# Kernel tuning notes

Measured on AMD Instinct MI355X. Metric: run time of the kernel, lower is better.

## Reference

```python
import math
import jax
import jax.numpy as jnp
from jax import lax
import numpy as np

D_MODEL = 1024
BATCH = 4
SEQ = 8192
DEPTH = 2

GRID_W = 64
CTX_LEN = 256

MLA_HEADS = 8
MLA_NOPE = 64
MLA_ROPE = 32
MLA_V = 64
MLA_Q_RANK = 384
MLA_KV_RANK = 256
MLA_WIDTH = MLA_HEADS * MLA_V
ROPE_BASE = 10000.0
Q_BLOCK = 128

SSD_HEADS = 8
SSD_HEAD_DIM = 64
SSD_WIDTH = SSD_HEADS * SSD_HEAD_DIM
SSD_GROUPS = 2
SSD_STATE = 64
SSD_CONV = 3
SSD_CHUNK = 128
SSD_CONV_DIM = SSD_WIDTH + 2 * SSD_GROUPS * SSD_STATE

MIX_SPLITS = (MLA_Q_RANK, MLA_KV_RANK, MLA_ROPE, MLA_WIDTH, SSD_WIDTH, SSD_CONV_DIM, 2 * SSD_HEADS)
MIX_IN = sum(MIX_SPLITS)
MIX_OUT = MLA_WIDTH + SSD_WIDTH

POOL_WINDOWS = (2, 4, 8, 16)
POOL_GROUPS = len(POOL_WINDOWS)
POOL_WIDTH = D_MODEL
POOL_GROUP_DIM = POOL_WIDTH // POOL_GROUPS

RMS_EPS = 1e-6


def _rmsnorm(x, w):
    xf = x.astype(jnp.float32)
    y = xf * lax.rsqrt(jnp.mean(xf * xf, axis=-1, keepdims=True) + RMS_EPS)
    return (y * w.astype(jnp.float32)).astype(x.dtype)


def _split(t, sizes):
    idx = np.cumsum(sizes)[:-1].tolist()
    return jnp.split(t, idx, axis=-1)


def _ident(t):
    return t


def _flip(t):
    return jnp.flip(t, axis=1)


def _axial_rope_tables(n):
    rows = n // GRID_W
    row = jnp.repeat(jnp.arange(rows, dtype=jnp.float32), GRID_W)
    col = jnp.tile(jnp.arange(GRID_W, dtype=jnp.float32), rows)
    axis_dim = MLA_ROPE // 2
    inv_freq = 1.0 / (ROPE_BASE ** (jnp.arange(0, axis_dim, 2, dtype=jnp.float32) / axis_dim))
    ang = jnp.concatenate([row[:, None] * inv_freq, col[:, None] * inv_freq], axis=-1)
    return jnp.cos(ang), jnp.sin(ang)


def _rope(t, cos, sin):
    half = t.shape[-1] // 2
    t1, t2 = t[..., :half], t[..., half:]
    out = jnp.concatenate([t1 * cos - t2 * sin, t2 * cos + t1 * sin], axis=-1)
    return out.astype(t.dtype)


def _mla_q(q_a, q_norm, w_uq):
    b, n, _ = q_a.shape
    q = (_rmsnorm(q_a, q_norm) @ w_uq).reshape(b, n, MLA_HEADS, MLA_NOPE + MLA_ROPE)
    return q[..., :MLA_NOPE], q[..., MLA_NOPE:]


def _mla_kv(kv_a, kv_norm, w_ukv):
    b, n, _ = kv_a.shape
    kv = (_rmsnorm(kv_a, kv_norm) @ w_ukv).reshape(b, n, MLA_HEADS, MLA_NOPE + MLA_V)
    return kv[..., :MLA_NOPE], kv[..., MLA_NOPE:]


def _block_attention(q_nope, q_pe, k_nope, k_pe, v):
    b, n, H, _ = q_nope.shape
    nb = n // Q_BLOCK
    scale = (MLA_NOPE + MLA_ROPE) ** -0.5

    def one_block(args):
        qn, qp = args
        s = jnp.einsum("bqhd,bkhd->bhqk", qn, k_nope) + jnp.einsum("bqhr,bkr->bhqk", qp, k_pe)
        p = jax.nn.softmax(s.astype(jnp.float32) * scale, axis=-1).astype(v.dtype)
        return jnp.einsum("bhqk,bkhd->bqhd", p, v)

    qn_b = q_nope.reshape(b, nb, Q_BLOCK, H, MLA_NOPE).transpose(1, 0, 2, 3, 4)
    qp_b = q_pe.reshape(b, nb, Q_BLOCK, H, MLA_ROPE).transpose(1, 0, 2, 3, 4)
    out = lax.map(one_block, (qn_b, qp_b))
    return out.transpose(1, 0, 2, 3, 4).reshape(b, n, H * MLA_V)


def _centred_dwconv(u, w, bias):
    n = u.shape[1]
    pad = SSD_CONV // 2
    up = jnp.pad(u, ((0, 0), (pad, pad), (0, 0)))
    out = bias
    for k in range(SSD_CONV):
        out = out + up[:, k:k + n] * w[k]
    return out


def _ssd_inputs(xbc, dt_raw, conv_w, conv_b, dt_bias):
    b, n, _ = xbc.shape
    u = jax.nn.silu(_centred_dwconv(xbc, conv_w, conv_b))
    xs, bs, cs = _split(u, (SSD_WIDTH, SSD_GROUPS * SSD_STATE, SSD_GROUPS * SSD_STATE))
    dt = jax.nn.softplus(dt_raw.astype(jnp.float32).reshape(b, n, 2, SSD_HEADS) + dt_bias.astype(jnp.float32))
    return (xs.reshape(b, n, SSD_HEADS, SSD_HEAD_DIM),
            bs.reshape(b, n, SSD_GROUPS, SSD_STATE),
            cs.reshape(b, n, SSD_GROUPS, SSD_STATE),
            dt)


def _segsum(a_cs):
    T = a_cs.shape[-1]
    diff = a_cs[..., :, None] - a_cs[..., None, :]
    return jnp.where(jnp.tril(jnp.ones((T, T), dtype=bool)), diff, -jnp.inf)


def _ssd_prepare(x, dt, A, B):
    b, L, H, P = x.shape
    G, N = B.shape[2], B.shape[3]
    R = H // G
    nc = L // SSD_CHUNK
    xd = (x.astype(jnp.float32) * dt[..., None]).reshape(b, nc, SSD_CHUNK, G, R, P)
    a = (dt * A).reshape(b, nc, SSD_CHUNK, G, R).transpose(0, 3, 4, 1, 2)
    a_cs = jnp.cumsum(a, axis=-1)
    bc = B.astype(jnp.float32).reshape(b, nc, SSD_CHUNK, G, N)
    return xd, a_cs, bc


def _ssd_pass_states(xd, a_cs, bc, h0):
    decay_to_end = jnp.exp(a_cs[..., -1:] - a_cs)
    states = jnp.einsum("bcsgn,bgrcs,bcsgrp->cbgrpn", bc, decay_to_end, xd)
    chunk_decay = jnp.exp(a_cs[..., -1]).transpose(3, 0, 1, 2)

    def step(h, inp):
        s, dec = inp
        return h * dec[..., None, None] + s, h

    return lax.scan(step, h0, (states, chunk_decay))


def _ssd_final_state(x, dt, A, B, h0):
    xd, a_cs, bc = _ssd_prepare(x, dt, A, B)
    h_final, _ = _ssd_pass_states(xd, a_cs, bc, h0)
    return h_final


def _ssd_scan(x, dt, A, B, C, h0):
    xd, a_cs, bc = _ssd_prepare(x, dt, A, B)
    h_final, h_in = _ssd_pass_states(xd, a_cs, bc, h0)
    b, nc = xd.shape[0], xd.shape[1]
    cc = C.astype(jnp.float32).reshape(b, nc, SSD_CHUNK, C.shape[2], C.shape[3])
    l_mat = jnp.exp(_segsum(a_cs))
    cb = jnp.einsum("bclgn,bcsgn->bgcls", cc, bc)
    y_diag = jnp.einsum("bgcls,bgrcls,bcsgrp->bclgrp", cb, l_mat, xd)
    y_off = jnp.einsum("bclgn,cbgrpn,bgrcl->bclgrp", cc, h_in, jnp.exp(a_cs))
    return (y_diag + y_off).reshape(x.shape), h_final


def _merge_branches(attn, gate_a, y_ssd, z, ssd_norm, w_out):
    b, n, _ = attn.shape
    y = y_ssd.reshape(b, n, SSD_WIDTH) * jax.nn.silu(z.astype(jnp.float32))
    ssd_out = _rmsnorm(y, ssd_norm).astype(attn.dtype)
    return jnp.concatenate([attn * jax.nn.silu(gate_a), ssd_out], axis=-1) @ w_out


def _mixing_sublayer(h_lat, h_ctx, need_ctx_out, cos, sin, w_in, q_norm, w_uq, kv_norm, w_ukv,
                     conv_w, conv_b, a_log, dt_bias, d_skip, ssd_norm, w_out):
    q_a_l, kv_a_l, kpe_l, ga_l, z_l, xbc_l, dtr_l = _split(h_lat @ w_in, MIX_SPLITS)
    q_a_c, kv_a_c, kpe_c, ga_c, z_c, xbc_c, dtr_c = _split(h_ctx @ w_in, MIX_SPLITS)

    kn_c, v_c = _mla_kv(kv_a_c, kv_norm, w_ukv)
    kn_l, v_l = _mla_kv(kv_a_l, kv_norm, w_ukv)
    qn_l, qp_l = _mla_q(q_a_l, q_norm, w_uq)
    qp_l = _rope(qp_l, cos[:, None, :], sin[:, None, :])
    kpe_l = _rope(kpe_l, cos, sin)
    attn_l = _block_attention(qn_l, qp_l,
                              jnp.concatenate([kn_c, kn_l], axis=1),
                              jnp.concatenate([kpe_c, kpe_l], axis=1),
                              jnp.concatenate([v_c, v_l], axis=1))

    xs_l, b_l, c_l, dt_l = _ssd_inputs(xbc_l, dtr_l, conv_w, conv_b, dt_bias)
    xs_c, b_c, c_c, dt_c = _ssd_inputs(xbc_c, dtr_c, conv_w, conv_b, dt_bias)
    bsz = h_lat.shape[0]
    h0 = jnp.zeros((bsz, SSD_GROUPS, SSD_HEADS // SSD_GROUPS, SSD_HEAD_DIM, SSD_STATE), jnp.float32)
    y_l, y_c = [], []
    for d in range(2):
        fl = _flip if d == 1 else _ident
        A = -jnp.exp(a_log[d].astype(jnp.float32))
        skip = d_skip[d].astype(jnp.float32)[:, None]
        if need_ctx_out:
            yc, hc = _ssd_scan(fl(xs_c), fl(dt_c[:, :, d]), A, fl(b_c), fl(c_c), h0)
            y_c.append(fl(yc) + skip * xs_c)
        else:
            hc = _ssd_final_state(fl(xs_c), fl(dt_c[:, :, d]), A, fl(b_c), h0)
        yl, _ = _ssd_scan(fl(xs_l), fl(dt_l[:, :, d]), A, fl(b_l), fl(c_l), hc)
        y_l.append(fl(yl) + skip * xs_l)

    out_l = _merge_branches(attn_l, ga_l, y_l[0] + y_l[1], z_l, ssd_norm, w_out)
    if not need_ctx_out:
        return out_l, None
    qn_c, qp_c = _mla_q(q_a_c, q_norm, w_uq)
    attn_c = _block_attention(qn_c, qp_c, kn_c, kpe_c, v_c)
    out_c = _merge_branches(attn_c, ga_c, y_c[0] + y_c[1], z_c, ssd_norm, w_out)
    return out_l, out_c


def _multiscale_pool(u, lin, scale):
    b, n, _ = u.shape
    uf = u.astype(jnp.float32).reshape(b, n, POOL_GROUPS, POOL_GROUP_DIM)
    csum = jnp.pad(jnp.cumsum(uf, axis=1), ((0, 0), (1, 0), (0, 0), (0, 0)))
    t = jnp.arange(n)
    diffs = []
    for g, w in enumerate(POOL_WINDOWS):
        lo = jnp.maximum(t - w // 2, 0)
        hi = jnp.minimum(t + (w - w // 2 - 1), n - 1)
        cg = csum[:, :, g]
        mean = (cg[:, hi + 1] - cg[:, lo]) / (hi - lo + 1).astype(jnp.float32)[:, None]
        diffs.append(mean - uf[:, :, g])
    m = jnp.stack(diffs, axis=2).astype(u.dtype)
    y = jnp.einsum("bngc,gcd->bngd", m, lin).reshape(b, n, POOL_WIDTH)
    return y * scale


def _pool_sublayer(h, w_in, pool_lin, pool_scale, w_out):
    u, g = _split(h @ w_in, (POOL_WIDTH, POOL_WIDTH))
    return (_multiscale_pool(u, pool_lin, pool_scale) * jax.nn.silu(g)) @ w_out


def setup_inputs(seed: int = 0) -> dict:
    key = jax.random.key(seed)
    keys = list(jax.random.split(key, 32))
    f32 = jnp.float32
    ne, no = (DEPTH + 1) // 2, DEPTH // 2

    def nrm(k, shape, scale):
        return jax.random.normal(k, shape, f32) * scale

    def gain(k, shape):
        return 1.0 + 0.02 * jax.random.normal(k, shape, f32)

    dt0 = jnp.exp(jax.random.uniform(keys[14], (ne, 2, SSD_HEADS), f32, math.log(1e-3), math.log(1e-1)))
    return {
        "x": nrm(keys[0], (BATCH, SEQ, D_MODEL), 1.0),
        "c": nrm(keys[1], (BATCH, D_MODEL), 1.0),
        "ctx": nrm(keys[2], (BATCH, CTX_LEN, D_MODEL), 1.0),
        "c_ctx": nrm(keys[3], (D_MODEL,), 1.0),
        "mod_w": nrm(keys[4], (DEPTH, D_MODEL, 3 * D_MODEL), D_MODEL ** -0.5),
        "mod_b": nrm(keys[5], (DEPTH, 3 * D_MODEL), 0.02),
        "norm_w": gain(keys[6], (DEPTH, D_MODEL)),
        "w_in_mix": nrm(keys[7], (ne, D_MODEL, MIX_IN), D_MODEL ** -0.5),
        "q_norm": gain(keys[8], (ne, MLA_Q_RANK)),
# ... rest of the reference not shown
```

## Files before the change

### kernel.hip

```cpp
#include <hip/hip_runtime.h>
#include <cstdint>
#include <cstdio>

typedef unsigned short bf16_t;
#define LAS __attribute__((address_space(3)))
__device__ __forceinline__ float bf2f(bf16_t v) { return __uint_as_float(((unsigned)v) << 16); }
typedef float f32x2_c __attribute__((ext_vector_type(2))); typedef __bf16 bf16x2_c __attribute__((ext_vector_type(2)));
__device__ __forceinline__ unsigned pk2f(float lo, float hi) { f32x2_c v = {lo, hi}; return __builtin_bit_cast(unsigned, __builtin_convertvector(v, bf16x2_c)); }
__device__ __forceinline__ bf16_t f2bf(float f) { return (bf16_t)(pk2f(f, 0.f) & 0xffffu); }
__device__ __forceinline__ float siluf(float x) { return x * __builtin_amdgcn_rcpf(1.f + __expf(-x)); }
__device__ __forceinline__ float softplusf(float x) { return fmaxf(x, 0.f) + log1pf(__expf(-fabsf(x))); }

constexpr int NB = 4, SEQ = 8192, DM = 1024, CTXL = 256, NKEY = SEQ + CTXL;
constexpr int ML = NB * SEQ, MC = NB * CTXL, MT = ML + MC;
constexpr int PN = 2560;
constexpr int C_QA = 0, C_KVA = 384, C_KPE = 640, C_GA = 672, C_Z = 1184, C_XBC = 1696, C_DT = 2464;
constexpr float RMS_EPS = 1e-6f;
constexpr float QSCALE = 0.10206207261596575f * 1.4426950408889634f;
constexpr int NT = 512;

constexpr size_t MiB = 1u << 20;
constexpr size_t WS_CTL = 0, CTL_ZERO_BYTES = 128 * 1024;
constexpr size_t WS_MODV = 1 * MiB;
constexpr size_t WS_COS = 3 * MiB, WS_SIN = 3 * MiB + 512 * 1024;
// ... 328 lines not shown
            __builtin_amdgcn_fence(__ATOMIC_ACQUIRE, "agent");
        }
        asm volatile("s_waitcnt vmcnt(0) lgkmcnt(0)" ::: "memory"); __builtin_amdgcn_s_barrier(); asm volatile("" ::: "memory");
        if (lane < 32) { const unsigned* slot = xbuf + (size_t)(gpm * BM + row) * 4; float tot = 0.f;
#pragma unroll
            for (int t = 0; t < 4; ++t) tot += __uint_as_float(__hip_atomic_load(slot + t, __ATOMIC_RELAXED, __HIP_MEMORY_SCOPE_AGENT));
            S[row] = rsqrtf(tot * (1.f / 1024.f) + eps); }
        asm volatile("s_waitcnt lgkmcnt(0)" ::: "memory"); __builtin_amdgcn_s_barrier(); asm volatile("" ::: "memory");
    }
};
typedef _Float16 h16x4 __attribute__((ext_vector_type(4)));
struct EpiResNorm { static constexpr bool PERM = false, AFTER_DRAIN = true;
    const float* res; const float* gate; _Float16* X1; bf16_t* Hn; const float* nw; const float* modn; PanelRms st; int rows_per_batch; int pad;
    __device__ __forceinline__ void operator()(const f32x4 (&)[2][2][4][2], const Unit&, int, int, int, int) const {}
    __device__ __forceinline__ void fused(f32x4 (&acc)[2][2][4][2], const Unit& u, int wr, int wc, int fr, int fq, PG8_LAS unsigned char* lds, int wid, int lane) const {
        typedef unsigned u32x2v __attribute__((ext_vector_type(2)));
        const PG8_LAS float* S = (const PG8_LAS float*)(lds + 8192);
        const int grow0 = (u.pm + st.pm_off) * BM, col0 = u.pn * BM + wc * 32 + 4 * fq; const int b = grow0 / rows_per_batch;
#pragma unroll
        for (int bj = 0; bj < 2; ++bj)
#pragma unroll
            for (int n = 0; n < 2; ++n) { const f32x4 gv = *(const f32x4*)(gate + b * 3072 + 2048 + col0 + bj * HALF + n * 16);
#pragma unroll
                for (int ai = 0; ai < 2; ++ai)
#pragma unroll
                    for (int m = 0; m < 4; ++m) acc[ai][bj][m][n] *= gv; }
#pragma unroll
        for (int ai = 0; ai < 2; ++ai)
#pragma unroll
            for (int m = 0; m < 4; ++m) { const size_t off = (size_t)(grow0 + ai * HALF + wr * 64 + m * 16 + fr) * 1024 + col0;
#pragma unroll
                for (int bj = 0; bj < 2; ++bj)
#pragma unroll
                    for (int n = 0; n < 2; ++n) acc[ai][bj][m][n] += __builtin_nontemporal_load((const f32x4*)(res + off + bj * HALF + n * 16));
                asm volatile("" : "+v"(acc[ai][0][m][0]), "+v"(acc[ai][0][m][1]), "+v"(acc[ai][1][m][0]), "+v"(acc[ai][1][m][1]));
                if (m == 3) asm volatile("" ::: "memory"); }
        f32x4 gn[2][2], shn[2][2];
#pragma unroll
        for (int bj = 0; bj < 2; ++bj)
#pragma unroll
            for (int n = 0; n < 2; ++n) { const int c = col0 + bj * HALF + n * 16;
                gn[bj][n] = *(const f32x4*)(nw + c) * (*(const f32x4*)(modn + b * 3072 + 1024 + c) + 1.f); shn[bj][n] = *(const f32x4*)(modn + b * 3072 + c); }
        st.publish(acc, u, wr, wc, fr, fq, lds, wid, lane);
#pragma unroll
        for (int ai = 0; ai < 2; ++ai)
#pragma unroll
            for (int m = 0; m < 4; ++m) { const size_t off = (size_t)(grow0 + ai * HALF + wr * 64 + m * 16 + fr) * 1024 + col0;
#pragma unroll
                for (int bj = 0; bj < 2; ++bj)
#pragma unroll
                    for (int n = 0; n < 2; ++n) *(h16x4*)(X1 + off + bj * HALF + n * 16) = __builtin_convertvector(acc[ai][bj][m][n], h16x4); }
        st.collect(u, lds, wid, lane);
#pragma unroll
        for (int ai = 0; ai < 2; ++ai)
#pragma unroll
            for (int m = 0; m < 4; ++m) { const int r = ai * HALF + wr * 64 + m * 16 + fr; const float rstd = S[r]; const size_t off = (size_t)(grow0 + r) * 1024 + col0;
#pragma unroll
                for (int bj = 0; bj < 2; ++bj)
#pragma unroll
                    for (int n = 0; n < 2; ++n) { const f32x4 x1 = acc[ai][bj][m][n];
                        const f32x4 o = x1 * rstd * gn[bj][n] + shn[bj][n];
                        u32x2v pk; pk.x = cvt_pk_bf16(o[0], o[1]); pk.y = cvt_pk_bf16(o[2], o[3]);
                        *(u32x2v*)(Hn + off + bj * HALF + n * 16) = pk; }
                asm volatile("" ::: "memory"); }
    }
};
struct EpiResFinal { static constexpr bool PERM = false, AFTER_DRAIN = true;
    const _Float16* res; const float* gate; float* out; const float* fw; PanelRms st; int rows_per_batch; int pad;
    __device__ __forceinline__ void operator()(const f32x4 (&)[2][2][4][2], const Unit&, int, int, int, int) const {}
    __device__ __forceinline__ void fused(f32x4 (&acc)[2][2][4][2], const Unit& u, int wr, int wc, int fr, int fq, PG8_LAS unsigned char* lds, int wid, int lane) const {
        const PG8_LAS float* S = (const PG8_LAS float*)(lds + 8192);
        const int grow0 = (u.pm + st.pm_off) * BM, col0 = u.pn * BM + wc * 32 + 4 * fq; const int b = grow0 / rows_per_batch;
#pragma unroll
        for (int bj = 0; bj < 2; ++bj)
#pragma unroll
            for (int n = 0; n < 2; ++n) { const f32x4 gv = *(const f32x4*)(gate + b * 3072 + 2048 + col0 + bj * HALF + n * 16);
#pragma unroll
                for (int ai = 0; ai < 2; ++ai)
#pragma unroll
                    for (int m = 0; m < 4; ++m) acc[ai][bj][m][n] *= gv; }
#pragma unroll
        for (int ai = 0; ai < 2; ++ai)
#pragma unroll
            for (int m = 0; m < 4; ++m) { const size_t off = (size_t)(grow0 + ai * HALF + wr * 64 + m * 16 + fr) * 1024 + col0;
#pragma unroll
                for (int bj = 0; bj < 2; ++bj)
#pragma unroll
                    for (int n = 0; n < 2; ++n) acc[ai][bj][m][n] += __builtin_convertvector(__builtin_nontemporal_load((const h16x4*)(res + off + bj * HALF + n * 16)), f32x4);
                asm volatile("" : "+v"(acc[ai][0][m][0]), "+v"(acc[ai][0][m][1]), "+v"(acc[ai][1][m][0]), "+v"(acc[ai][1][m][1]));
                if (m == 3) asm volatile("" ::: "memory"); }
        f32x4 fwv[2][2];
#pragma unroll
        for (int bj = 0; bj < 2; ++bj)
#pragma unroll
            for (int n = 0; n < 2; ++n) fwv[bj][n] = *(const f32x4*)(fw + col0 + bj * HALF + n * 16);
        st.run(acc, u, wr, wc, fr, fq, lds, wid, lane);
#pragma unroll
        for (int ai = 0; ai < 2; ++ai)
#pragma unroll
            for (int m = 0; m < 4; ++m) { const int r = ai * HALF + wr * 64 + m * 16 + fr; const float rstd = S[r]; const size_t off = (size_t)(grow0 + r) * 1024 + col0;
#pragma unroll
                for (int bj = 0; bj < 2; ++bj)
#pragma unroll
                    for (int n = 0; n < 2; ++n) __builtin_nontemporal_store(acc[ai][bj][m][n] * rstd * fwv[bj][n], (f32x4*)(out + off + bj * HALF + n * 16));
                asm volatile("" ::: "memory"); }
    }
};
template <class Epi, class Sched, bool ALIGN_EPI = false, bool SP2 = false>
__device__ __forceinline__ void gemm_phase(PG8_LAS unsigned char* lds, const Gemm g, const Sched& S, const Epi& E) {
    int tid_ = TIDX; asm volatile("" : "+v"(tid_));
    const int tid = tid_, wid = __builtin_amdgcn_readfirstlane(tid >> 6), lane = tid & 63, wr = wid >> 2, wc = wid & 3, fr = lane & 15, fq = lane >> 4;
    const int K = g.K, nt = K / BK;
    unsigned voffA[2], voffB[2];
#pragma unroll
    for (int i = 0; i < 2; ++i) { int R, C; stage_rc(tid * 16 + i * 8192, R, C); const int Rb = Epi::PERM ? ((R & ~31) + perm32(R & 31)) : R;
        voffA[i] = (unsigned)(R * g.lda + C) * 2u; voffB[i] = (unsigned)(Rb * K + C) * 2u; }
    const unsigned kstep = (unsigned)(BK * 2);
    const unsigned hsA = (unsigned)HALF * g.lda * 2u, hsB = (unsigned)HALF * K * 2u;
    const unsigned tsA = 2 * hsA, tsB = 2 * hsB, apo = (unsigned)g.a_pn_off * 2u;
    const unsigned ldsw = (unsigned)wid * 1024u;
    const int aoff = lds_byte(wr * 64 + fr, fq * 8), boff = lds_byte(wc * 32 + fr, fq * 8);
#define PG8_SA(b, h) (((b) * 2 + (h)) * HTB)
#define PG8_SB(b, h) ((4 + (b) * 2 + (h)) * HTB)
#define PG8_STAGEX(rs, bufoff, goff, voff) do { _Pragma("unroll") for (int _i = 0; _i < 2; ++_i) \
        __builtin_amdgcn_raw_ptr_buffer_load_lds((rs), (PG8_LAS void*)(lds + (bufoff) + ldsw + _i * 8192), 16, (int)(voff)[_i], (int)(goff), 0, 0); } while (0)
#define PG8_STAGEA(bufoff, goff, voff) PG8_STAGEX(rsA, bufoff, goff, voff)
#define PG8_STAGEB(bufoff, goff, voff) PG8_STAGEX(rsB, bufoff, goff, voff)
#define PG8_LDA(dst, b, h) do { _Pragma("unroll") for (int m = 0; m < 4; ++m) _Pragma("unroll") for (int k = 0; k < 2; ++k) dst[m][k] = *(const PG8_LAS bf16x8*)(lds + PG8_SA(b, h) + aoff + m * 2048 + k * 1024); } while (0)
#define PG8_LDB(dst, b, h) do { _Pragma("unroll") for (int n = 0; n < 2; ++n) _Pragma("unroll") for (int k = 0; k < 2; ++k) dst[n][k] = *(const PG8_LAS bf16x8*)(lds + PG8_SB(b, h) + boff + n * 2048 + k * 1024); } while (0)
#define PG8_MMA(ai, bj, At, Bt) do { __builtin_amdgcn_s_setprio(1); _Pragma("unroll") for (int m = 0; m < 4; ++m) _Pragma("unroll") for (int n = 0; n < 2; ++n) _Pragma("unroll") for (int k = 0; k < 2; ++k) \
        acc[ai][bj][m][n] = __builtin_amdgcn_mfma_f32_16x16x32_bf16(Bt[n][k], At[m][k], acc[ai][bj][m][n], 0, 0, 0); __builtin_amdgcn_s_setprio(0); } while (0)
#define PG8_WAIT_V(n) asm volatile("s_waitcnt vmcnt(" #n ")" ::: "memory")
#define PG8_WAIT_L(n) asm volatile("s_waitcnt lgkmcnt(" #n ")" ::: "memory")
#define PG8_BAR __builtin_amdgcn_s_barrier()
#define PG8_SCHED __builtin_amdgcn_sched_barrier(0)
    Unit cur, nxt; int ui = 0;
    if (!S.next(0, cur)) return;
// ... 232 lines not shown
    pv_mma(o, vf, pa0, pa1, pa2, pa3); partialSM<VAR, false>(pB0, pB1, m_reg, negm, alB);
    AT_RESC(alB);
    AT_WAITBAR(1);
    if (j + 3 < NTL) AT_DMA(j + 3);
    vfrag_issue(vf, vb0 + (j & 3) * SLOT_B);
    AT_SBAR(); AT_QKT(pA0, pA1, j + 1);
    finishSM<VAR>(pB0, pB1, alB, l_reg, pa0, pa1, pa2, pa3); AT_SBAR();
    pv_mma(o, vf, pa0, pa1, pa2, pa3); partialSM<VAR, false>(pA0, pA1, m_reg, negm, alA);
    AT_RESC(alA);
    if (j + 3 < NTL) AT_WAITBAR(1); else AT_WAITBAR(0);
  }
  vfrag_issue(vf, vb0 + ((NTL - 2) & 3) * SLOT_B);
  AT_SBAR(); AT_QKT(pB0, pB1, NTL - 1);
  finishSM<VAR>(pA0, pA1, alA, l_reg, pa0, pa1, pa2, pa3); AT_SBAR();
  pv_mma(o, vf, pa0, pa1, pa2, pa3); partialSM<VAR, false>(pB0, pB1, m_reg, negm, alB);
  AT_RESC(alB);
  finishSM<VAR>(pB0, pB1, alB, l_reg, pa0, pa1, pa2, pa3); AT_SBAR();
  pv_d0(o, vb0 + ((NTL - 1) & 3) * SLOT_B, pa0, pa1, pa2, pa3);
  if (hi == 0) li_l[r32] = l_reg; asm volatile("s_waitcnt lgkmcnt(0)" ::: "memory");
  float rli[16];
#pragma unroll
  for (int r = 0; r < 16; ++r) rli[r] = __builtin_amdgcn_rcpf(li_l[crow(r, hi)]);
#pragma unroll
  for (int r = 0; r < 16; ++r) { const int orow = wid * QBLK + crow(r, hi);
#pragma unroll
    for (int d0 = 0; d0 < 2; ++d0) { if (VAR != 0 && seq >= 0) continue; const float ga = bf2f(GA[(long)orow * ga_pitch + d0 * 32 + r32]);
      Ob[(long)orow * o_pitch + d0 * 32 + r32] = f2bf(o[d0][r] * rli[r] * (ga * __builtin_amdgcn_rcpf(1.f + __expf(-ga)))); } }
  asm volatile("s_waitcnt vmcnt(0) lgkmcnt(0)" ::: "memory"); __builtin_amdgcn_s_barrier();
#undef AT_DMA
#undef AT_WAITBAR
#undef AT_QKT
#undef AT_RESC
}
#undef AT_KSWZ
#undef AT_SBAR
}


namespace ssd {
using attn::bf16x8; using attn::s16x4; using attn::f32x16; using attn::u32x4;
constexpr int LC = 128, NCH = 66;
constexpr int L_X = 0, L_B = 65536, L_C = 81920, L_CS = 98304, L_DT = L_CS + 4096, L_SC = L_DT + 4096;
constexpr float LOG2E = 1.4426950408889634f;
__device__ __forceinline__ int rimg(int row, int c) { return row * 128 + ((c ^ (row & 7)) << 4); }
__device__ __forceinline__ int chunk_row(int b, int c) { return c < 2 ? ML + b * CTXL + c * LC : b * SEQ + (c - 2) * LC; }
__device__ __forceinline__ float bfbits2f(short v) { return __uint_as_float(((unsigned)(unsigned short)v) << 16); }
template <bool STEP3> __device__ __forceinline__ float load_chunk(const bf16_t* __restrict__ U, const float* __restrict__ DTS, const float* __restrict__ a_log, int rowbase, int g, char* lds) {
    int tid_ = TIDX; asm volatile("" : "+v"(tid_)); const int tid = tid_;
    constexpr int NLD = STEP3 ? 12 : 10, NB2 = NLD / 2;
#pragma unroll
    for (int hb = 0; hb < 2; ++hb) {
        bf16x8 stg[NB2];
#pragma unroll
        for (int q = 0; q < NB2; ++q) { const int it = hb * NB2 + q; const int i = tid + it * NT;
            if (it < 8) { const int s = i >> 5, cc = i & 31; stg[q] = *(const bf16x8*)(U + (size_t)(rowbase + s) * 768 + g * 256 + cc * 8); }
            else if (it < 10) { const int j = i - 4096, s = j >> 3, c = j & 7; stg[q] = *(const bf16x8*)(U + (size_t)(rowbase + s) * 768 + 512 + g * 64 + c * 8); }
            else { const int j = i - 5120, s = j >> 3, c = j & 7; stg[q] = *(const bf16x8*)(U + (size_t)(rowbase + s) * 768 + 640 + g * 64 + c * 8); } }
#pragma unroll
        for (int q = 0; q < NB2; ++q) { const int it = hb * NB2 + q; const int i = tid + it * NT;
            if (it < 8) { const int s = i >> 5, cc = i & 31, hh = cc >> 3, c8 = (cc & 7) * 8; *(bf16x8*)(lds + L_X + hh * 16384 + attn::v_st(s, c8)) = stg[q]; }
            else if (it < 10) { const int j = i - 4096, s = j >> 3, c = j & 7; *(bf16x8*)(lds + L_B + (STEP3 ? rimg(s, c) : attn::v_st(s, c * 8))) = stg[q]; }
            else { const int j = i - 5120, s = j >> 3, c = j & 7; *(bf16x8*)(lds + L_C + rimg(s, c)) = stg[q]; } }
    }
    const int w = tid >> 6, lane = tid & 63, d = w >> 2, hh = w & 3, h = g * 4 + hh;
    const float A2 = -__expf(a_log[d * 8 + h]) * LOG2E;
    const int s0 = d ? 127 - lane : lane, s1 = d ? 63 - lane : 64 + lane;
// ... 108 lines not shown
                    SSD_SBAR();
                    attn::pv_one<0>(t0, vbx + st * 8192, pa0, pa1, pa2, pa3); attn::pv_one<1>(t1, vbx + st * 8192, pa0, pa1, pa2, pa3);
                }
            }
            y0 += t0; y1 += t1;
        }
#pragma unroll
        for (int r = 0; r < 16; ++r) { bf16_t* yr = Y + (size_t)(rowbase + 32 * lt + attn::crow(r, hi)) * 512 + h * 64 + r32; yr[0] = f2bf(y0[r]); yr[32] = f2bf(y1[r]); }
    }
    __syncthreads();
#undef SSD_HLOAD
}
#undef SSD_PK
#undef SSD_SBAR
}

struct Ptrs {
    const float *x, *c, *ctx, *c_ctx, *mod_w, *mod_b, *norm_w, *w_in_mix, *q_norm, *w_uq, *kv_norm, *w_ukv, *conv_w, *conv_b, *a_log, *dt_bias, *d_skip, *ssd_norm,
        *w_out_mix, *w_in_pool, *pool_lin, *pool_scale, *w_out_pool, *final_norm;
    float* out; char* ws;
};


__device__ __forceinline__ unsigned pk2(float lo, float hi) { return (unsigned)f2bf(lo) | ((unsigned)f2bf(hi) << 16); }
typedef unsigned v4u __attribute__((ext_vector_type(4)));
__device__ __forceinline__ void tr_item(const float* W, int ldw, int Nsrc, int K, bf16_t* WT, int row_off, const float* kscale, int ks_off, const float* nscale, float gscale,
                                        LAS float* scr, int item, int nblk, int lane) {
    const int kb = item / nblk, nb = item % nblk, k0 = 64 * kb, n0 = 32 * nb;
    const int n4 = n0 + 4 * (lane & 7); const bool nin = n4 < Nsrc;
    f32x4 ns = {gscale, gscale, gscale, gscale};
    if (nscale && nin) { const f32x4 t = *(const f32x4*)(nscale + n4); ns = t * gscale; }
#pragma unroll
    for (int i = 0; i < 8; ++i) { const int kk = 8 * i + (lane >> 3);
        f32x4 w = nin ? __builtin_nontemporal_load((const f32x4*)(W + (size_t)(k0 + kk) * ldw + n4)) : (f32x4){0.f, 0.f, 0.f, 0.f};
        if (kscale && (k0 + kk) >= ks_off) w = w * kscale[k0 + kk - ks_off];
        w = w * ns;
        LAS float* d = scr + kk * 33 + 4 * (lane & 7); d[0] = w[0]; d[1] = w[1]; d[2] = w[2]; d[3] = w[3]; }
    asm volatile("s_waitcnt lgkmcnt(0)" ::: "memory");
    const int c = lane & 7;
#pragma unroll
    for (int j = 0; j < 4; ++j) { const int n = (lane >> 3) + 8 * j; const LAS float* sp = scr + (8 * c) * 33 + n;
        v4u o; o.x = pk2(sp[0 * 33], sp[1 * 33]); o.y = pk2(sp[2 * 33], sp[3 * 33]); o.z = pk2(sp[4 * 33], sp[5 * 33]); o.w = pk2(sp[6 * 33], sp[7 * 33]);
        *(v4u*)(WT + (size_t)(row_off + n0 + n) * K + k0 + 8 * c) = o; }
    asm volatile("s_waitcnt lgkmcnt(0)" ::: "memory");
}
__device__ __forceinline__ void ph_weights(const Ptrs& P, LAS unsigned char* L) {
    const int lane = TIDX & 63, wv = TIDX >> 6;
    LAS float* scr = (LAS float*)(L + wv * 16384);
    const int gw = blockIdx.x * (NT / 64) + wv, NGW = gridDim.x * (NT / 64);
    constexpr int I1 = 16 * 80, I2 = 6 * 24, I3 = 4 * 32, I4 = 16 * 32, I5 = 16 * 64, I6 = 4 * 32, I7 = 16 * 32;
    for (int it = gw; it < I1 + I2 + I3 + I4 + I5 + I6 + I7; it += NGW) {
        int r = it;
        if (r < I1) { tr_item(P.w_in_mix, 2480, 2480, 1024, (bf16_t*)(P.ws + WS_WT1), 0, nullptr, 0, nullptr, 1.f, scr, r, 80, lane); continue; } r -= I1;
        if (r < I2) { tr_item(P.w_uq, 768, 768, 384, (bf16_t*)(P.ws + WS_WTQ), 0, P.q_norm, 0, nullptr, QSCALE, scr, r, 24, lane); continue; } r -= I2;
        if (r < I3) { tr_item(P.w_ukv, 1024, 1024, 256, (bf16_t*)(P.ws + WS_WTKV), 0, P.kv_norm, 0, nullptr, 1.f, scr, r, 32, lane); continue; } r -= I3;
        if (r < I4) { tr_item(P.w_out_mix, 1024, 1024, 1024, (bf16_t*)(P.ws + WS_WTO), 0, P.ssd_norm, 512, nullptr, 1.f, scr, r, 32, lane); continue; } r -= I4;
        if (r < I5) { tr_item(P.w_in_pool, 2048, 2048, 1024, (bf16_t*)(P.ws + WS_WTP), 0, nullptr, 0, nullptr, 1.f, scr, r, 64, lane); continue; } r -= I5;
        if (r < I6) { const int g = r / 32; tr_item(P.pool_lin + (size_t)g * 65536, 256, 256, 256, (bf16_t*)(P.ws + WS_WTL), g * 256, nullptr, 0, P.pool_scale + g * 256, 1.f, scr, r % 32, 8, lane); continue; } r -= I6;
        tr_item(P.w_out_pool, 1024, 1024, 1024, (bf16_t*)(P.ws + WS_WTOP), 0, nullptr, 0, nullptr, 1.f, scr, r, 32, lane);
    }
}

__device__ __forceinline__ void ph_modvec(const Ptrs& P, LAS unsigned char* L) {
    float* modv = (float*)(P.ws + WS_MODV);
    LAS float* sv = (LAS float*)L;
    LAS float* red = (LAS float*)(L + 20480);
    const int tid = TIDX;
    for (int i = tid; i < 5 * 1024; i += NT) { const int v = i >> 10, k = i & 1023; sv[i] = siluf(v < 4 ? P.c[v * 1024 + k] : P.c_ctx[k]); }
    __syncthreads();
    for (int it = blockIdx.x; it < 2 * 128; it += gridDim.x) {
        const int layer = it >> 7, col0 = (it & 127) * 24;
        if (tid < 384) { const int c4 = tid % 6, kg = tid / 6;
            const float* wp = P.mod_w + ((size_t)layer * 1024 + kg * 16) * 3072 + col0 + c4 * 4;
            f32x4 w[16];
#pragma unroll
            for (int r = 0; r < 16; ++r) w[r] = __builtin_nontemporal_load((const f32x4*)(wp + (size_t)r * 3072));
            f32x4 acc[5];
#pragma unroll
            for (int v = 0; v < 5; ++v) acc[v] = (f32x4){0.f, 0.f, 0.f, 0.f};
#pragma unroll
            for (int r = 0; r < 16; ++r)
#pragma unroll
                for (int v = 0; v < 5; ++v) acc[v] += w[r] * sv[v * 1024 + kg * 16 + r];
#pragma unroll
            for (int v = 0; v < 5; ++v) { LAS float* d = red + (kg * 5 + v) * 24 + c4 * 4; d[0] = acc[v][0]; d[1] = acc[v][1]; d[2] = acc[v][2]; d[3] = acc[v][3]; }
        }
        __syncthreads();
        if (tid < 120) { const int v = tid / 24, cc = tid % 24; float a = 0.f;
#pragma unroll 8
            for (int kg = 0; kg < 64; ++kg) a += red[(kg * 5 + v) * 24 + cc];
            modv[(layer * 5 + v) * 3072 + col0 + cc] = a + P.mod_b[layer * 3072 + col0 + cc]; }
        __syncthreads();
    }
    float* COS = (float*)(P.ws + WS_COS); float* SIN = (float*)(P.ws + WS_SIN);
    GSTRIDE(idx, SEQ * 16) {
        int t = (int)(idx / 16), j = (int)(idx % 16);
        float pos = (float)(j < 8 ? t / 64 : t % 64);
        float invf = 1.0f / powf(10000.0f, (float)(2 * (j & 7)) / 16.0f);
        float ang = pos * invf;
        COS[idx] = cosf(ang); SIN[idx] = sinf(ang);
    }
}
template <bool HAS_CTX> __device__ __forceinline__ void ph_norm_mod(const float* xl, const float* ctx, int nrows, const float* norm_w, const float* modv, bf16_t* H) {
    const int tid = TIDX, lane = tid & 63, gw = blockIdx.x * (NT / 64) + (tid >> 6), NGW = gridDim.x * (NT / 64);
    f32x4 nw[4];
#pragma unroll
    for (int j = 0; j < 4; ++j) nw[j] = *(const f32x4*)(norm_w + 4 * lane + 256 * j);
#define NM_SRC(r) ((!HAS_CTX || (r) < ML) ? xl + (size_t)(r) * DM : ctx + (size_t)((r) - ML) * DM)
    int vc = -1; f32x4 scv[4], shv[4];
    for (int row = 2 * gw; row < nrows; row += 2 * NGW) {
        f32x4 xv[2][4];
#pragma unroll
        for (int q = 0; q < 2; ++q) { const float* src = NM_SRC(row + q);
#pragma unroll
            for (int j = 0; j < 4; ++j) xv[q][j] = __builtin_nontemporal_load((const f32x4*)(src + 4 * lane + 256 * j)); }
        { const int v = (!HAS_CTX || row < ML) ? row / SEQ : 4;
          if (v != vc) { vc = v;
#pragma unroll
              for (int j = 0; j < 4; ++j) { const int k = 4 * lane + 256 * j; shv[j] = *(const f32x4*)(modv + v * 3072 + k); scv[j] = *(const f32x4*)(modv + v * 3072 + 1024 + k) + 1.f; } } }
#pragma unroll
        for (int q = 0; q < 2; ++q) { const int r = row + q; float ss = 0.f;
#pragma unroll
            for (int j = 0; j < 4; ++j) ss += (xv[q][j].x * xv[q][j].x + xv[q][j].y * xv[q][j].y) + (xv[q][j].z * xv[q][j].z + xv[q][j].w * xv[q][j].w);
            ss = wave_sum(ss);
            const float rstd = rsqrtf(ss * (1.f / DM) + RMS_EPS);
#pragma unroll
            for (int j = 0; j < 4; ++j) { const int k = 4 * lane + 256 * j;
                const f32x4 o = xv[q][j] * rstd * nw[j] * scv[j] + shv[j];
                uint2 w; w.x = pk2f(o.x, o.y); w.y = pk2f(o.z, o.w);
                *(uint2*)(H + (size_t)r * DM + k) = w; } }
    }
#undef NM_SRC
}
template <int RT, class Epi>
__device__ __forceinline__ void ph_gemm(const bf16_t* A, int lda, const float* W, int ldw, int M, int N, int K, const float* kscale, int ks_off, const Epi& E) {
    const int ncb = (N + NT - 1) / NT, nitems = ncb * (M / RT);
    for (int it = blockIdx.x; it < nitems; it += gridDim.x) {
        const int cb = it % ncb, rg = it / ncb; const int col = cb * NT + TIDX, row0 = rg * RT;
        float acc[RT];
#pragma unroll
        for (int r = 0; r < RT; ++r) acc[r] = 0.f;
        if (col < N) {
            for (int k = 0; k < K; ++k) {
                float w = W[(size_t)k * ldw + col];
                if (kscale && k >= ks_off) w *= kscale[k - ks_off];
#pragma unroll
                for (int r = 0; r < RT; ++r) acc[r] += bf2f(A[(size_t)(row0 + r) * lda + k]) * w;
            }
// ... 42 lines not shown
            *(v4u_*)(uo + (size_t)r * 768) = o; }
    }
    const float* DT = (const float*)(P.ws + WS_DT); float* DTS = (float*)(P.ws + WS_DTS);
    GSTRIDE(idx, MT * 16) DTS[idx] = softplusf(DT[idx] + P.dt_bias[idx % 16]);
}
__device__ __forceinline__ void ph_ssd_states(const Ptrs& P, unsigned char* lds) {
    const bf16_t* U = (const bf16_t*)(P.ws + WS_U); const float* DTS = (const float*)(P.ws + WS_DTS);
    for (int it = blockIdx.x; it < NB * ssd::NCH * 2; it += gridDim.x) { const int b = it / (ssd::NCH * 2), rem = it % (ssd::NCH * 2);
        ssd::states_item(U, DTS, P.a_log, (bf16_t*)(P.ws + WS_SST), (float*)(P.ws + WS_CD), b, rem >> 1, rem & 1, (char*)lds); }
}
__device__ __forceinline__ void ph_ssd_chunkscan(const Ptrs& P) {
    bf16_t* SST = (bf16_t*)(P.ws + WS_SST); const float* CD = (const float*)(P.ws + WS_CD);
    GSTRIDE(idx, NB * 2 * 8 * 2048) {
        const int e2 = (int)(idx & 2047); const int bdh = __builtin_amdgcn_readfirstlane((int)(idx >> 11));
        const int h = bdh & 7, d = (bdh >> 3) & 1, b = bdh >> 4;
        unsigned Sv[ssd::NCH];
#pragma unroll
        for (int k = 0; k < ssd::NCH; ++k) { const int c = d == 0 ? k : (k < 2 ? 1 - k : 67 - k); const size_t ci = (((size_t)b * ssd::NCH + c) * 2 + d) * 8 + h; Sv[k] = *(const unsigned*)(SST + ci * 4096 + 2 * e2); }
        float h0 = 0.f, h1 = 0.f;
#pragma unroll
        for (int k = 0; k < ssd::NCH; ++k) { const int c = d == 0 ? k : (k < 2 ? 1 - k : 67 - k); const size_t ci = (((size_t)b * ssd::NCH + c) * 2 + d) * 8 + h;
            if (k >= 2) *(unsigned*)(SST + ci * 4096 + 2 * e2) = pk2f(h0, h1);
            const float dec = CD[ci];
            h0 = h0 * dec + __uint_as_float(Sv[k] << 16); h1 = h1 * dec + __uint_as_float(Sv[k] & 0xffff0000u); }
    }
}
__device__ __forceinline__ void ph_ssd_out(const Ptrs& P, unsigned char* lds);
template <int VAR> __device__ __forceinline__ void ph_attn_mfma(const Ptrs& P, unsigned char* lds) {
    const bf16_t* Q = (const bf16_t*)(P.ws + WS_Q); const bf16_t* Kb = (const bf16_t*)(P.ws + WS_K); const bf16_t* Vb = (const bf16_t*)(P.ws + WS_V);
    const bf16_t* PR = (const bf16_t*)(P.ws + WS_PROJ); bf16_t* CAT = (bf16_t*)P.out;
    const int G = gridDim.x, c = blockIdx.x; const int vcu = (G % 8 == 0) ? (c % 8) * (G / 8) + c / 8 : c;
    for (int unit = vcu; unit < NB * 8 * 32; unit += G) {
        const int bh = unit >> 5, qb = unit & 31; const int b = bh >> 3, h = bh & 7; const int row0 = b * SEQ + qb * 256;
        attn::attn_unit<VAR>(Q + ((size_t)bh * SEQ + qb * 256) * 96, Kb + (size_t)bh * NKEY * 96, Vb + (size_t)bh * NKEY * 64, NKEY,
                        CAT + (size_t)row0 * DM + h * 64, DM, PR + (size_t)row0 * PN + C_GA + h * 64, PN, (char*)lds, (LAS unsigned char*)lds);
    }
}

__device__ __forceinline__ void merge_rows(const Ptrs& P, int row_begin, int row_end, int gw, int NGW) {
    const bf16_t* Y = (const bf16_t*)(P.ws + WS_H); const bf16_t* U = (const bf16_t*)(P.ws + WS_U); const bf16_t* PR = (const bf16_t*)(P.ws + WS_PROJ); bf16_t* CAT = (bf16_t*)P.out;
    int lane = lane_id_(); asm volatile("" : "+v"(lane));
    typedef unsigned v4u_ __attribute__((ext_vector_type(4)));
    const int h = lane >> 3; const float sk = P.d_skip[h] + P.d_skip[8 + h];
    for (int row = row_begin + 4 * gw; row < row_end; row += 4 * NGW) {
        v4u_ yv[4], xv[4], zv[4];
#pragma unroll
        for (int q = 0; q < 4; ++q) { const size_t r = (size_t)(row + q);
            yv[q] = *(const v4u_*)(Y + r * 512 + 8 * lane); xv[q] = *(const v4u_*)(U + r * 768 + 8 * lane); zv[q] = *(const v4u_*)(PR + r * PN + C_Z + 8 * lane); }
#pragma unroll
        for (int q = 0; q < 4; ++q) { float v[8]; float ss = 0.f;
#pragma unroll
            for (int i = 0; i < 4; ++i) {
                const float y0 = __uint_as_float(yv[q][i] << 16), y1 = __uint_as_float(yv[q][i] & 0xffff0000u), x0 = __uint_as_float(xv[q][i] << 16), x1 = __uint_as_float(xv[q][i] & 0xffff0000u);
                const float z0 = __uint_as_float(zv[q][i] << 16), z1 = __uint_as_float(zv[q][i] & 0xffff0000u);
                v[2 * i] = (y0 + sk * x0) * siluf(z0); v[2 * i + 1] = (y1 + sk * x1) * siluf(z1); ss += v[2 * i] * v[2 * i] + v[2 * i + 1] * v[2 * i + 1]; }
            ss = wave_sum(ss);
            const float rstd = rsqrtf(ss * (1.f / 512.f) + RMS_EPS);
            v4u_ o;
#pragma unroll
            for (int i = 0; i < 4; ++i) o[i] = pk2f(v[2 * i] * rstd, v[2 * i + 1] * rstd);
            *(v4u_*)(CAT + (size_t)(row + q) * DM + 512 + 8 * lane) = o; }
    }
}
__device__ __forceinline__ void ph_merge(const Ptrs& P) { const int tid = TIDX; merge_rows(P, 0, ML, blockIdx.x * (NT / 64) + (tid >> 6), gridDim.x * (NT / 64)); }

__device__ __forceinline__ void ph_ssd_out(const Ptrs& P, unsigned char* lds) {
    const bf16_t* U = (const bf16_t*)(P.ws + WS_U); const float* DTS = (const float*)(P.ws + WS_DTS);
// ... 247 lines not shown
```

Before: 1.650 ms.

## Restructure attention into a single-stream software pipeline and drop nontemporal hints

Adds a new attention unit that overlaps each tile's QK^T MFMAs with the previous tile's PV MFMAs. It uses a 4-slot LDS ring fed by buffer-to-LDS DMA two tiles ahead, with barriers between the QK^T and softmax stages. Separately, nontemporal loads and stores in the GEMM epilogues, the weight prep, the modulation GEMV and the norm are replaced with ordinary cached accesses. The aim is better MFMA utilisation in attention and more cache reuse of residual and weight data. The costs are extra barriers per tile and possible cache pollution from streamed data.

```diff
diff --git a/kernel.hip b/kernel.hip
--- a/kernel.hip
+++ b/kernel.hip
@@ -384,7 +384,7 @@
 #pragma unroll
                 for (int bj = 0; bj < 2; ++bj)
 #pragma unroll
-                    for (int n = 0; n < 2; ++n) acc[ai][bj][m][n] += __builtin_nontemporal_load((const f32x4*)(res + off + bj * HALF + n * 16));
+                    for (int n = 0; n < 2; ++n) acc[ai][bj][m][n] += *(const f32x4*)(res + off + bj * HALF + n * 16);
                 asm volatile("" : "+v"(acc[ai][0][m][0]), "+v"(acc[ai][0][m][1]), "+v"(acc[ai][1][m][0]), "+v"(acc[ai][1][m][1]));
                 if (m == 3) asm volatile("" ::: "memory"); }
         f32x4 gn[2][2], shn[2][2];
@@ -438,7 +438,7 @@
 #pragma unroll
                 for (int bj = 0; bj < 2; ++bj)
 #pragma unroll
-                    for (int n = 0; n < 2; ++n) acc[ai][bj][m][n] += __builtin_convertvector(__builtin_nontemporal_load((const h16x4*)(res + off + bj * HALF + n * 16)), f32x4);
+                    for (int n = 0; n < 2; ++n) acc[ai][bj][m][n] += __builtin_convertvector(*(const h16x4*)(res + off + bj * HALF + n * 16), f32x4);
                 asm volatile("" : "+v"(acc[ai][0][m][0]), "+v"(acc[ai][0][m][1]), "+v"(acc[ai][1][m][0]), "+v"(acc[ai][1][m][1]));
                 if (m == 3) asm volatile("" ::: "memory"); }
         f32x4 fwv[2][2];
@@ -454,7 +454,7 @@
 #pragma unroll
                 for (int bj = 0; bj < 2; ++bj)
 #pragma unroll
-                    for (int n = 0; n < 2; ++n) __builtin_nontemporal_store(acc[ai][bj][m][n] * rstd * fwv[bj][n], (f32x4*)(out + off + bj * HALF + n * 16));
+                    for (int n = 0; n < 2; ++n) *(f32x4*)(out + off + bj * HALF + n * 16) = acc[ai][bj][m][n] * rstd * fwv[bj][n];
                 asm volatile("" ::: "memory"); }
     }
 };
@@ -753,6 +753,110 @@
 #undef AT_QKT
 #undef AT_RESC
 }
+
+__device__ __forceinline__ void pv_mma_nw(f32x16* o, const VFrag& f, bf16x8 pa0, bf16x8 pa1, bf16x8 pa2, bf16x8 pa3) {
+#define AT_PK(L, H) (bf16x8){L[0], L[1], L[2], L[3], H[0], H[1], H[2], H[3]}
+  o[0] = __builtin_amdgcn_mfma_f32_32x32x16_bf16(pa0, AT_PK(f.l[0][0], f.h[0][0]), o[0], 0, 0, 0); o[1] = __builtin_amdgcn_mfma_f32_32x32x16_bf16(pa0, AT_PK(f.l[1][0], f.h[1][0]), o[1], 0, 0, 0);
+  o[0] = __builtin_amdgcn_mfma_f32_32x32x16_bf16(pa1, AT_PK(f.l[0][1], f.h[0][1]), o[0], 0, 0, 0); o[1] = __builtin_amdgcn_mfma_f32_32x32x16_bf16(pa1, AT_PK(f.l[1][1], f.h[1][1]), o[1], 0, 0, 0);
+  o[0] = __builtin_amdgcn_mfma_f32_32x32x16_bf16(pa2, AT_PK(f.l[0][2], f.h[0][2]), o[0], 0, 0, 0); o[1] = __builtin_amdgcn_mfma_f32_32x32x16_bf16(pa2, AT_PK(f.l[1][2], f.h[1][2]), o[1], 0, 0, 0);
+  o[0] = __builtin_amdgcn_mfma_f32_32x32x16_bf16(pa3, AT_PK(f.l[0][3], f.h[0][3]), o[0], 0, 0, 0); o[1] = __builtin_amdgcn_mfma_f32_32x32x16_bf16(pa3, AT_PK(f.l[1][3], f.h[1][3]), o[1], 0, 0, 0);
+#undef AT_PK
+}
+__device__ __forceinline__ void softmax_seg(f32x16& p0, f32x16& p1, float& m_reg, f32x16& negm, float& l_reg, f32x16* o, float* al_l, int r32, int hi, bool first,
+                                            bf16x8& pa0, bf16x8& pa1, bf16x8& pa2, bf16x8& pa3) {
+  const float pmax = rowmax32(p0, p1);
+  float alpha = 1.f;
+  if (first || !__builtin_expect(__all(pmax <= THR), 1)) {
+    const float dl = first ? pmax : fmaxf(pmax, 0.f);
+    m_reg += dl; alpha = first ? 0.f : __builtin_amdgcn_exp2f(-dl);
+#pragma unroll
+    for (int r = 0; r < 16; ++r) { p0[r] -= dl; p1[r] -= dl; negm[r] = -m_reg; }
+    if (!first) { if (hi == 0) al_l[r32] = alpha; asm volatile("s_waitcnt lgkmcnt(0)" ::: "memory");
+#pragma unroll
+      for (int d = 0; d < 2; ++d)
+#pragma unroll
+        for (int r = 0; r < 16; ++r) o[d][r] *= al_l[crow(r, hi)]; }
+  }
+#pragma unroll
+  for (int r = 0; r < 16; ++r) p0[r] = __builtin_amdgcn_exp2f(p0[r]);
+#pragma unroll
+  for (int r = 0; r < 16; ++r) p1[r] = __builtin_amdgcn_exp2f(p1[r]);
+  float ps = 0;
+#pragma unroll
+  for (int r = 0; r < 16; ++r) ps += p0[r];
+#pragma unroll
+  for (int r = 0; r < 16; ++r) ps += p1[r];
+  { auto rr = __builtin_amdgcn_permlane32_swap(__float_as_uint(ps), __float_as_uint(ps), false, false);
+    ps = __uint_as_float(rr[0]) + __uint_as_float(rr[1]); }
+  l_reg = l_reg * alpha + ps;
+#define AT_PK4(P, BASE, OUT) do { unsigned a0 = cvtpk(P[BASE + 0], P[BASE + 1]), a1 = cvtpk(P[BASE + 2], P[BASE + 3]);   \
+    unsigned b0 = cvtpk(P[BASE + 4], P[BASE + 5]), b1 = cvtpk(P[BASE + 6], P[BASE + 7]);                              \
+    auto r0 = __builtin_amdgcn_permlane32_swap(a0, b0, false, false); auto r1 = __builtin_amdgcn_permlane32_swap(a1, b1, false, false); \
+    u32x4 w = {r0[0], r1[0], r0[1], r1[1]}; OUT = *reinterpret_cast<bf16x8*>(&w); } while (0)
+  AT_PK4(p0, 0, pa0); AT_PK4(p0, 8, pa1); AT_PK4(p1, 0, pa2); AT_PK4(p1, 8, pa3);
+#undef AT_PK4
+}
+template <int VAR> __device__ __forceinline__ void attn_unit_st(const bf16_t* __restrict__ Qb, const bf16_t* __restrict__ Kh, const bf16_t* __restrict__ Vh, int seq,
+                                          bf16_t* __restrict__ Ob, int o_pitch, const bf16_t* __restrict__ GA, int ga_pitch, char* lds, LAS unsigned char* L3) {
+  int tid_ = TIDX; asm volatile("" : "+v"(tid_));
+  const int tid = tid_, lane = tid & 63, r32 = lane & 31, hi = lane >> 5; const int wid = __builtin_amdgcn_readfirstlane(tid >> 6);
+  const bool grpA = wid < 4;
+  float* ws = (float*)(lds + LDS_WS) + wid * 64; float* li_l = ws; float* al_l = ws + 32;
+  float m_reg = 0.f, l_reg = 0; f32x16 o[2] = {}; bf16x8 qr[6]; f32x16 negm = {}; VFrag vf; f32x16 p0 = {}, p1 = {}; bf16x8 pa0 = {}, pa1 = {}, pa2 = {}, pa3 = {};
+  int koff0, koff1, voff;
+  { const int s0 = 64 * wid + lane, row0 = s0 / 13, c0 = s0 - row0 * 13; koff0 = row0 * 192 + (c0 < 12 ? c0 : 0) * 16;
+    const int s1 = s0 + 512, row1 = s1 / 13, c1 = s1 - row1 * 13; koff1 = row1 * 192 + (c1 < 12 ? c1 : 0) * 16;
+    const int sub = s0 >> 5, kk = (sub >> 1) * 8 + ((s0 & 31) >> 2), k = (kk & ~0xC) | ((kk & 4) << 1) | ((kk & 8) >> 1), c = (sub & 1) * 32 + (s0 & 3) * 8; voff = k * 128 + c * 2; }
+  const bool k2 = wid < 5;
+  const __amdgpu_buffer_rsrc_t rsK = __builtin_amdgcn_make_buffer_rsrc((void*)Kh, 0, 0x7ffffff0, 0x00020000), rsV = __builtin_amdgcn_make_buffer_rsrc((void*)Vh, 0, 0x7ffffff0, 0x00020000);
+#define AT_DMA(t) do { const int so_ = ((t) & 3) * SLOT_B; \
+    __builtin_amdgcn_raw_ptr_buffer_load_lds(rsK, (LAS void*)(L3 + so_ + wid * 1024), 16, koff0, (t) * (64 * 192), 0, 0); \
+    if (k2) __builtin_amdgcn_raw_ptr_buffer_load_lds(rsK, (LAS void*)(L3 + so_ + (wid + 8) * 1024), 16, koff1, (t) * (64 * 192), 0, 0); \
+    __builtin_amdgcn_raw_ptr_buffer_load_lds(rsV, (LAS void*)(L3 + so_ + SLOT_KB + wid * 1024), 16, voff, (t) * (64 * 128), 0, 0); } while (0)
+#define AT_WAITBAR(n) do { if (k2) asm volatile("s_waitcnt vmcnt(" #n "*3) lgkmcnt(0)" ::: "memory"); else asm volatile("s_waitcnt vmcnt(" #n "*2) lgkmcnt(0)" ::: "memory"); AT_SBAR(); __builtin_amdgcn_s_barrier(); AT_SBAR(); } while (0)
+#define AT_BAR() do { AT_SBAR(); __builtin_amdgcn_s_barrier(); AT_SBAR(); } while (0)
+  const int NTL = seq / KVBLK;
+  const bf16_t* Qw = Qb + (long)(wid * QBLK + r32) * DQK + hi * 8;
+#pragma unroll
+  for (int d0 = 0; d0 < 6; ++d0) qr[d0] = *reinterpret_cast<const bf16x8*>(Qw + d0 * 16);
+  AT_DMA(0); AT_DMA(1);
+  const int kb = r32 * KROWB + hi * 16;
+  const int vb0 = (int)(uintptr_t)lds + SLOT_KB + v_rd_base(lane);
+#define AT_SEG_M(t) do { const char* ks_ = lds + ((t) & 3) * SLOT_B + kb; bf16x8 kf0[6], kf1[6]; \
+    _Pragma("unroll") for (int d0 = 0; d0 < 6; ++d0) { kf0[d0] = *reinterpret_cast<const bf16x8*>(ks_ + d0 * 32); kf1[d0] = *reinterpret_cast<const bf16x8*>(ks_ + 32 * KROWB + d0 * 32); } \
+    AT_SBAR(); __builtin_amdgcn_s_setprio(1); if ((t) >= 1) pv_mma_nw(o, vf, pa0, pa1, pa2, pa3); \
+    p0 = __builtin_amdgcn_mfma_f32_32x32x16_bf16(kf0[0], qr[0], negm, 0, 0, 0); p1 = __builtin_amdgcn_mfma_f32_32x32x16_bf16(kf1[0], qr[0], negm, 0, 0, 0); \
+    _Pragma("unroll") for (int d0 = 1; d0 < 6; ++d0) { p0 = __builtin_amdgcn_mfma_f32_32x32x16_bf16(kf0[d0], qr[d0], p0, 0, 0, 0); p1 = __builtin_amdgcn_mfma_f32_32x32x16_bf16(kf1[d0], qr[d0], p1, 0, 0, 0); } __builtin_amdgcn_s_setprio(0); } while (0)
+#define AT_SEG_V(t) do { vfrag_issue(vf, vb0 + ((t) & 3) * SLOT_B); AT_SBAR(); \
+    softmax_seg(p0, p1, m_reg, negm, l_reg, o, al_l, r32, hi, (t) == 0, pa0, pa1, pa2, pa3); asm volatile("s_waitcnt lgkmcnt(0)" ::: "memory"); } while (0)
+  if (k2) asm volatile("s_waitcnt vmcnt(3)" ::: "memory"); else asm volatile("s_waitcnt vmcnt(2)" ::: "memory");
+  AT_BAR();
+  if (!grpA) AT_BAR();
+  for (int t = 0; t < NTL; ++t) {
+    if (t + 2 < NTL) AT_DMA(t + 2);
+    AT_SEG_M(t);
+    if (t + 2 < NTL) AT_WAITBAR(1); else AT_WAITBAR(0);
+    AT_SEG_V(t);
+    AT_BAR();
+  }
+  pv_mma_nw(o, vf, pa0, pa1, pa2, pa3);
+  if (grpA) AT_BAR();
+  if (hi == 0) li_l[r32] = l_reg; asm volatile("s_waitcnt lgkmcnt(0)" ::: "memory");
+  float rli[16];
+#pragma unroll
+  for (int r = 0; r < 16; ++r) rli[r] = __builtin_amdgcn_rcpf(li_l[crow(r, hi)]);
+#pragma unroll
+  for (int r = 0; r < 16; ++r) { const int orow = wid * QBLK + crow(r, hi);
+#pragma unroll
+    for (int d0 = 0; d0 < 2; ++d0) { const float ga = bf2f(GA[(long)orow * ga_pitch + d0 * 32 + r32]);
+      Ob[(long)orow * o_pitch + d0 * 32 + r32] = f2bf(o[d0][r] * rli[r] * (ga * __builtin_amdgcn_rcpf(1.f + __expf(-ga)))); } }
+  asm volatile("s_waitcnt vmcnt(0) lgkmcnt(0)" ::: "memory"); __builtin_amdgcn_s_barrier();
+#undef AT_DMA
+#undef AT_WAITBAR
+#undef AT_BAR
+#undef AT_SEG_M
+#undef AT_SEG_V
+}
 #undef AT_KSWZ
 #undef AT_SBAR
 }
@@ -927,7 +1031,7 @@
     if (nscale && nin) { const f32x4 t = *(const f32x4*)(nscale + n4); ns = t * gscale; }
 #pragma unroll
     for (int i = 0; i < 8; ++i) { const int kk = 8 * i + (lane >> 3);
-        f32x4 w = nin ? __builtin_nontemporal_load((const f32x4*)(W + (size_t)(k0 + kk) * ldw + n4)) : (f32x4){0.f, 0.f, 0.f, 0.f};
+        f32x4 w = nin ? *(const f32x4*)(W + (size_t)(k0 + kk) * ldw + n4) : (f32x4){0.f, 0.f, 0.f, 0.f};
         if (kscale && (k0 + kk) >= ks_off) w = w * kscale[k0 + kk - ks_off];
         w = w * ns;
         LAS float* d = scr + kk * 33 + 4 * (lane & 7); d[0] = w[0]; d[1] = w[1]; d[2] = w[2]; d[3] = w[3]; }
@@ -969,7 +1073,7 @@
             const float* wp = P.mod_w + ((size_t)layer * 1024 + kg * 16) * 3072 + col0 + c4 * 4;
             f32x4 w[16];
 #pragma unroll
-            for (int r = 0; r < 16; ++r) w[r] = __builtin_nontemporal_load((const f32x4*)(wp + (size_t)r * 3072));
+            for (int r = 0; r < 16; ++r) w[r] = *(const f32x4*)(wp + (size_t)r * 3072);
             f32x4 acc[5];
 #pragma unroll
             for (int v = 0; v < 5; ++v) acc[v] = (f32x4){0.f, 0.f, 0.f, 0.f};
@@ -1008,7 +1112,7 @@
 #pragma unroll
         for (int q = 0; q < 2; ++q) { const float* src = NM_SRC(row + q);
 #pragma unroll
-            for (int j = 0; j < 4; ++j) xv[q][j] = __builtin_nontemporal_load((const f32x4*)(src + 4 * lane + 256 * j)); }
+            for (int j = 0; j < 4; ++j) xv[q][j] = *(const f32x4*)(src + 4 * lane + 256 * j); }
         { const int v = (!HAS_CTX || row < ML) ? row / SEQ : 4;
           if (v != vc) { vc = v;
 #pragma unroll
@@ -1117,7 +1221,7 @@
     const int G = gridDim.x, c = blockIdx.x; const int vcu = (G % 8 == 0) ? (c % 8) * (G / 8) + c / 8 : c;
     for (int unit = vcu; unit < NB * 8 * 32; unit += G) {
         const int bh = unit >> 5, qb = unit & 31; const int b = bh >> 3, h = bh & 7; const int row0 = b * SEQ + qb * 256;
-        attn::attn_unit<VAR>(Q + ((size_t)bh * SEQ + qb * 256) * 96, Kb + (size_t)bh * NKEY * 96, Vb + (size_t)bh * NKEY * 64, NKEY,
+        attn::attn_unit_st<VAR>(Q + ((size_t)bh * SEQ + qb * 256) * 96, Kb + (size_t)bh * NKEY * 96, Vb + (size_t)bh * NKEY * 64, NKEY,
                         CAT + (size_t)row0 * DM + h * 64, DM, PR + (size_t)row0 * PN + C_GA + h * 64, PN, (char*)lds, (LAS unsigned char*)lds);
     }
 }
```

New measurement: 1.622 ms. Within noise of the previous version (-1.7%).
